# Performance work log

Measured on AMD Instinct MI355X. Metric: run time of the kernel, lower is better.

## Reference

```python
import math
import numpy as np
import jax
import jax.numpy as jnp
from jax import lax

D_MODEL = 1024
BATCH = 2
SEQ = 8192
DEPTH = 2

CTX_LEN = 256
GRID_W = 64
N_EVEN = (DEPTH + 1) // 2
N_ODD = DEPTH // 2

SSD_HEADS = 16
SSD_HEAD_DIM = 64
SSD_WIDTH = SSD_HEADS * SSD_HEAD_DIM
SSD_GROUPS = 2
SSD_STATE = 128
SSD_CHUNK = 128
CONV_K = 5
CONV_CH = SSD_WIDTH + 2 * SSD_GROUPS * SSD_STATE

GLA_HEADS = 4
GLA_KEY_DIM = 128
GLA_VAL_DIM = 256
GLA_K = GLA_HEADS * GLA_KEY_DIM
GLA_V = GLA_HEADS * GLA_VAL_DIM
GLA_RANK = 16
GLA_GATE_NORMALIZER = 16.0
GLA_CHUNK = 64

E_SPLITS = (SSD_WIDTH, CONV_CH, 2 * SSD_HEADS, GLA_K, GLA_K, GLA_V, GLA_V, 2 * GLA_RANK)
E_IN = SSD_WIDTH + CONV_CH + 2 * SSD_HEADS + 2 * GLA_K + 2 * GLA_V + 2 * GLA_RANK
E_MIX = SSD_WIDTH + GLA_V

ATT_HEADS = 16
ATT_KV_HEADS = 4
ATT_GROUP = ATT_HEADS // ATT_KV_HEADS
ATT_HEAD_DIM = 128
ATT_W = ATT_HEADS * ATT_HEAD_DIM
ATT_KV_W = ATT_KV_HEADS * ATT_HEAD_DIM
WINDOW = 128
ATT_BLOCK = 128
ROPE_BASE = 10000.0
ROPE_FREQS = ATT_HEAD_DIM // 4
O_IN = 2 * ATT_KV_W + 2 * ATT_W
NORM_EPS = 1e-6


def rms_norm(t, g):
    tf = t.astype(jnp.float32)
    y = tf * lax.rsqrt(jnp.mean(tf * tf, axis=-1, keepdims=True) + NORM_EPS)
    return (y * g.astype(jnp.float32)).astype(t.dtype)


def split_cols(t, sizes):
    idx = np.cumsum(np.array(sizes))[:-1].tolist()
    return jnp.split(t, idx, axis=-1)


def _flip(t):
    return jnp.flip(t, axis=1)


def adaln(cvec, w, b):
    mod = (jnp.dot(jax.nn.silu(cvec), w) + b)[:, None, :]
    return jnp.split(mod, 3, axis=-1)


def centered_dwconv(t, w, b):
    half = (w.shape[0] - 1) // 2
    out = lax.conv_general_dilated(t, w.astype(t.dtype)[:, None, :], window_strides=(1,), padding=[(half, half)],
                                   dimension_numbers=('NWC', 'WIO', 'NWC'), feature_group_count=t.shape[-1])
    return out + b.astype(t.dtype)


def ssd_scan(xs, dt, a, bm, cm, init):
    bsz, seq, _, hd = xs.shape
    T = SSD_CHUNK
    nc = seq // T
    G, R, N = SSD_GROUPS, SSD_HEADS // SSD_GROUPS, SSD_STATE
    xdt = (xs * dt[..., None]).reshape(bsz, nc, T, G, R, hd)
    cs = jnp.cumsum((dt * a).reshape(bsz, nc, T, G, R), axis=2)
    bm = bm.reshape(bsz, nc, T, G, N)
    cm = cm.reshape(bsz, nc, T, G, N)
    incl = jnp.tril(jnp.ones((T, T), bool))[:, :, None, None]
    seg = jnp.exp(jnp.where(incl, cs[:, :, :, None] - cs[:, :, None, :], -jnp.inf))
    cb = jnp.einsum('bcign,bcjgn->bcijg', cm, bm)
    y_diag = jnp.einsum('bcijg,bcijgr,bcjgrp->bcigrp', cb, seg, xdt)
    u = jnp.einsum('bctgn,bctgr,bctgrp->bcgrpn', bm, jnp.exp(cs[:, :, -1:] - cs), xdt)
    chunk_decay = jnp.exp(cs[:, :, -1])

    def step(state, inp):
        d, uc = inp
        return d[..., None, None] * state + uc, state

    final, starts = lax.scan(step, init, (jnp.moveaxis(chunk_decay, 1, 0), jnp.moveaxis(u, 1, 0)))
    starts = jnp.moveaxis(starts, 0, 1)
    y_off = jnp.einsum('bcign,bcigr,bcgrpn->bcigrp', cm, jnp.exp(cs), starts)
    return (y_diag + y_off).reshape(bsz, seq, SSD_HEADS, hd), final


def ssd_mixer(z, xbc, dt_raw, conv_w, conv_b, dt_bias, a_log, d_skip, norm_g, init):
    bsz, seq, _ = z.shape
    xbc = jax.nn.silu(centered_dwconv(xbc, conv_w, conv_b))
    xs, bm, cm = split_cols(xbc, (SSD_WIDTH, SSD_GROUPS * SSD_STATE, SSD_GROUPS * SSD_STATE))
    xs = xs.reshape(bsz, seq, SSD_HEADS, SSD_HEAD_DIM)
    bm = bm.reshape(bsz, seq, SSD_GROUPS, SSD_STATE)
    cm = cm.reshape(bsz, seq, SSD_GROUPS, SSD_STATE)
    dt = jax.nn.softplus(dt_raw.reshape(bsz, seq, 2, SSD_HEADS) + dt_bias.astype(jnp.float32))
    a = -jnp.exp(a_log.astype(jnp.float32))
    y_f, fin_f = ssd_scan(xs, dt[:, :, 0], a[0], bm, cm, init[0])
    y_b, fin_b = ssd_scan(_flip(xs), _flip(dt[:, :, 1]), a[1], _flip(bm), _flip(cm), init[1])
    y = y_f + _flip(y_b) + d_skip.astype(jnp.float32)[:, None] * xs
    gsz = SSD_WIDTH // SSD_GROUPS
    y = y.reshape(bsz, seq, SSD_GROUPS, gsz) * jax.nn.silu(z).reshape(bsz, seq, SSD_GROUPS, gsz)
    y = rms_norm(y, norm_g.reshape(SSD_GROUPS, gsz))
    return y.reshape(bsz, seq, SSD_WIDTH), (fin_f, fin_b)


def gla_scan(q, k, v, lg, init):
    bsz, seq, nh, dk = q.shape
    dv = v.shape[-1]
    T = GLA_CHUNK
    nc = seq // T
    q = q.reshape(bsz, nc, T, nh, dk) * (dk ** -0.5)
    k = k.reshape(bsz, nc, T, nh, dk)
    v = v.reshape(bsz, nc, T, nh, dv)
    cs = jnp.cumsum(lg.reshape(bsz, nc, T, nh, dk), axis=2)
    q_dec = q * jnp.exp(cs)
    att = jnp.einsum('bcihd,bcjhd->bchij', q_dec, k * jnp.exp(-cs))
    att = jnp.where(jnp.tril(jnp.ones((T, T), bool)), att, 0.0)
    o_intra = jnp.einsum('bchij,bcjhe->bcihe', att, v)
    u = jnp.einsum('bcthd,bcthe->bchde', k * jnp.exp(cs[:, :, -1:] - cs), v)
    chunk_decay = jnp.exp(cs[:, :, -1])

    def step(state, inp):
        d, uc = inp
        return d[..., None] * state + uc, state

    final, starts = lax.scan(step, init, (jnp.moveaxis(chunk_decay, 1, 0), jnp.moveaxis(u, 1, 0)))
    starts = jnp.moveaxis(starts, 0, 1)
    o_inter = jnp.einsum('bcthd,bchde->bcthe', q_dec, starts)
    return (o_intra + o_inter).reshape(bsz, seq, nh, dv), final


def gla_mixer(q, k, v, g, g_lr, gate_w, gate_b, norm_g, init):
    bsz, seq, _ = q.shape
    lr = g_lr.reshape(bsz, seq, 2, GLA_RANK)
    logits = jnp.einsum('bldr,drk->bldk', lr, gate_w.astype(jnp.float32)) + gate_b.astype(jnp.float32)
    lg = (jax.nn.log_sigmoid(logits) / GLA_GATE_NORMALIZER).reshape(bsz, seq, 2, GLA_HEADS, GLA_KEY_DIM)
    qh = q.reshape(bsz, seq, GLA_HEADS, GLA_KEY_DIM)
    kh = k.reshape(bsz, seq, GLA_HEADS, GLA_KEY_DIM)
    vh = v.reshape(bsz, seq, GLA_HEADS, GLA_VAL_DIM)
    o_f, fin_f = gla_scan(qh, kh, vh, lg[:, :, 0], init[0])
    o_b, fin_b = gla_scan(_flip(qh), _flip(kh), _flip(vh), _flip(lg[:, :, 1]), init[1])
    o = rms_norm(o_f + _flip(o_b), norm_g.reshape(GLA_HEADS, GLA_VAL_DIM)).reshape(bsz, seq, GLA_V)
    return o * jax.nn.silu(g), (fin_f, fin_b)


def even_layer(x, xc, c, c_ctx, norm_g, mod_w, mod_b, w_in, conv_w, conv_b, dt_bias, a_log, d_skip,
               ssd_norm, gla_gate_w, gla_gate_b, gla_norm, w_out, update_ctx):
    f32 = jnp.float32

    def branch_inputs(stream, cvec):
        shift, scale, gate = adaln(cvec, mod_w, mod_b)
        h = rms_norm(stream, norm_g) * (1 + scale) + shift
        return [p.astype(f32) for p in split_cols(jnp.dot(h, w_in), E_SPLITS)], gate

    def mixers(parts, ssd_init, gla_init):
        z, xbc, dt_raw, q, k, v, g, g_lr = parts
        y_ssd, ssd_fin = ssd_mixer(z, xbc, dt_raw, conv_w, conv_b, dt_bias, a_log, d_skip, ssd_norm, ssd_init)
        y_gla, gla_fin = gla_mixer(q, k, v, g, g_lr, gla_gate_w, gla_gate_b, gla_norm, gla_init)
        return jnp.concatenate([y_ssd, y_gla], axis=-1), ssd_fin, gla_fin

    bsz = x.shape[0]
    ssd0 = jnp.zeros((bsz, SSD_GROUPS, SSD_HEADS // SSD_GROUPS, SSD_HEAD_DIM, SSD_STATE), f32)
    gla0 = jnp.zeros((bsz, GLA_HEADS, GLA_KEY_DIM, GLA_VAL_DIM), f32)
    ctx_parts, ctx_gate = branch_inputs(xc, c_ctx[None])
    y_c, ssd_fin, gla_fin = mixers(ctx_parts, (ssd0, ssd0), (gla0, gla0))
    lat_parts, lat_gate = branch_inputs(x, c)
    y, _, _ = mixers(lat_parts, ssd_fin, gla_fin)
    x = x + (lat_gate * jnp.dot(y, w_out)).astype(x.dtype)
    if update_ctx:
        xc = xc + (ctx_gate * jnp.dot(y_c, w_out)).astype(xc.dtype)
    return x, xc


def axial_rope_tables(seq):
    rows = seq // GRID_W
    row = jnp.repeat(jnp.arange(rows, dtype=jnp.float32), GRID_W)
    col = jnp.tile(jnp.arange(GRID_W, dtype=jnp.float32), rows)
    inv = 1.0 / (ROPE_BASE ** (jnp.arange(ROPE_FREQS, dtype=jnp.float32) / ROPE_FREQS))
    ang = jnp.stack([row[:, None] * inv, col[:, None] * inv], axis=1)
    return jnp.cos(ang), jnp.sin(ang)


def apply_axial_rope(t, cos, sin):
    bsz, seq, nh, dh = t.shape
    t = t.reshape(bsz, seq, nh, 2, 2, ROPE_FREQS)
    t1, t2 = t[..., 0, :], t[..., 1, :]
    cs = cos[None, :, None]
    sn = sin[None, :, None]
    return jnp.stack([t1 * cs - t2 * sn, t2 * cs + t1 * sn], axis=-2).reshape(bsz, seq, nh, dh)


def _heads(t, n):
    return t.reshape(t.shape[0], t.shape[1], n, ATT_HEAD_DIM)


def band_blocks(t, nb):
    tp = jnp.pad(t, ((0, 0), (ATT_BLOCK, ATT_BLOCK), (0, 0), (0, 0)))
    tp = tp.reshape(t.shape[0], nb + 2, ATT_BLOCK, t.shape[2], t.shape[3])
    return jnp.concatenate([tp[:, :-2], tp[:, 1:-1], tp[:, 2:]], axis=2)


def band_mask(nb, seq):
    qpos = jnp.arange(nb)[:, None] * ATT_BLOCK + jnp.arange(ATT_BLOCK)[None]
    kpos = (jnp.arange(nb)[:, None] - 1) * ATT_BLOCK + jnp.arange(3 * ATT_BLOCK)[None]
    inside = (kpos >= 0) & (kpos < seq)
    return (jnp.abs(qpos[:, :, None] - kpos[:, None, :]) <= WINDOW) & inside[:, None, :]


def attend_with_sink(qb, key_sets, sink):
    scores = []
    for k, _, mask in key_sets:
        spec = 'bnqhgd,bnkhd->bnhgqk' if k.ndim == 5 else 'bnqhgd,bkhd->bnhgqk'
        s = jnp.einsum(spec, qb, k)
        if mask is not None:
            s = jnp.where(mask[None, :, None, None], s, -jnp.inf)
        scores.append(s)
    sink_l = sink.reshape(ATT_KV_HEADS, ATT_GROUP)[None, None, :, :, None, None]
    m = sink_l
    for s in scores:
        m = jnp.maximum(m, jnp.max(s, axis=-1, keepdims=True))
    denom = jnp.exp(sink_l - m)[..., 0]
    out = 0.0
    for s, (_, v, _) in zip(scores, key_sets):
        p = jnp.exp(s - m)
        denom = denom + jnp.sum(p, axis=-1)
        spec = 'bnhgqk,bnkhd->bnqhgd' if v.ndim == 5 else 'bnhgqk,bkhd->bnqhgd'
        out = out + jnp.einsum(spec, p, v)
    return out / jnp.moveaxis(denom, -1, 2)[..., None]


def odd_layer(x, xc, c, c_ctx, norm_g, mod_w, mod_b, w_in, q_norm, k_norm, sink, w_out, update_ctx):
    f32 = jnp.float32
    bsz, seq, _ = x.shape
    n_ctx = xc.shape[1]
    scale = ATT_HEAD_DIM ** -0.5
# ... rest of the reference not shown
```

## Files before the change

kernel.hip:

```cpp
#include <hip/hip_runtime.h>
#include <hip/hip_cooperative_groups.h>
#include <stdint.h>
#include <math.h>
#include <cstdio>
namespace cg = cooperative_groups;
#ifndef PROBE_SKIP
#define PROBE_SKIP 0
#endif
#ifndef PROBE_MASK
#define PROBE_MASK 0u
#endif

typedef unsigned short bf16_t;
#define DEV __device__ __forceinline__

DEV float bf2f(bf16_t v) { return __uint_as_float(((unsigned)v) << 16); }
typedef float f32x2_t __attribute__((ext_vector_type(2))); typedef __bf16 bf16x2_t __attribute__((ext_vector_type(2)));
DEV unsigned pk2(float lo, float hi) { const f32x2_t v = {lo, hi}; const bf16x2_t b = __builtin_convertvector(v, bf16x2_t); return __builtin_bit_cast(unsigned, b); }
DEV bf16_t f2bf(float f) { return (bf16_t)(pk2(f, 0.f) & 0xffffu); }
DEV float fexp(float x) { return __builtin_amdgcn_exp2f(x * 1.4426950408889634f); }
DEV float siluf(float x) { return x / (1.f + fexp(-x)); }
DEV float silu_fast(float x) { return x * __builtin_amdgcn_rcpf(1.f + fexp(-x)); }
DEV float softplusf(float x) { return x > 20.f ? x : log1pf(fexp(x)); }
DEV float logsigmoidf(float x) { return fminf(x, 0.f) - log1pf(fexp(-fabsf(x))); }
// ... 162 lines not shown
        f32x4 gv[2][2];
#pragma unroll
        for (int bj = 0; bj < 2; ++bj)
#pragma unroll
            for (int n = 0; n < 2; ++n) gv[bj][n] = *(const f32x4*)(gate + col0 + bj * HALF + n * 16);
#pragma unroll
        for (int ai = 0; ai < 2; ++ai)
#pragma unroll
            for (int m = 0; m < 4; ++m) { const size_t off = (size_t)(u.pm * BM + ai * HALF + wr * 64 + m * 16 + fr) * 1024 + col0;
#pragma unroll
                for (int bj = 0; bj < 2; ++bj)
#pragma unroll
                    for (int n = 0; n < 2; ++n) { const f32x4 r = *(const f32x4*)(res + off + bj * HALF + n * 16); const f32x4 ov_ = r + gv[bj][n] * acc[ai][bj][m][n]; if (do_store) *(f32x4*)(out + off + bj * HALF + n * 16) = ov_; } }
    }
};
template <class Epi, class Sched, bool ALIGN_EPI = false, bool SP2 = false>
__device__ __forceinline__ void gemm_phase(PG8_LAS unsigned char* lds, const Gemm g, const Sched& S, const Epi& E) {
    const int tid = threadIdx.x, wid = __builtin_amdgcn_readfirstlane(tid >> 6), lane = tid & 63, wr = wid >> 2, wc = wid & 3, fr = lane & 15, fq = lane >> 4;
    const int K = g.K, nt = K / BK;
    unsigned voffA[2], voffB[2];
#pragma unroll
    for (int i = 0; i < 2; ++i) { int R, C; stage_rc(tid * 16 + i * 8192, R, C); const int Rb = Epi::PERM ? ((R & ~31) + perm32(R & 31)) : R;
        voffA[i] = (unsigned)(R * K + C) * 2u; voffB[i] = (unsigned)(Rb * K + C) * 2u; }
    const size_t kstep = (size_t)(BK * 2);
    const size_t hstep = (size_t)HALF * K * 2;
    const size_t tstep = 2 * hstep;
    const unsigned ldsw = (unsigned)wid * 1024u;
    const int aoff = lds_byte(wr * 64 + fr, fq * 8), boff = lds_byte(wc * 32 + fr, fq * 8);
#define PG8_SA(b, h) (((b) * 2 + (h)) * HTB)
#define PG8_SB(b, h) ((4 + (b) * 2 + (h)) * HTB)
#define PG8_STAGE(bufoff, gbase, voff) do { _Pragma("unroll") for (int _i = 0; _i < 2; ++_i) \
        __builtin_amdgcn_global_load_lds((const unsigned*)((const char*)(gbase) + (voff)[_i]), (PG8_LAS unsigned*)(lds + (bufoff) + ldsw + _i * 8192), 16, 0, 0); } while (0)
// ... 24 lines not shown
        if (wr == 1) PG8_BAR;
        PG8_WAIT_V(2); PG8_BAR;
        PG8_STAGE(PG8_SB(1, 0), cB + kstep, voffB); PG8_STAGE(PG8_SA(1, 0), cA + kstep, voffA); PG8_STAGE(PG8_SB(1, 1), cB + hstep + kstep, voffB);
        PG8_WAIT_V(6); PG8_BAR;
    } else {
        PG8_STAGE(PG8_SB(0, 0), cB, voffB); PG8_STAGE(PG8_SA(0, 0), cA, voffA); PG8_STAGE(PG8_SB(0, 1), cB + hstep, voffB); PG8_STAGE(PG8_SA(0, 1), cA + hstep, voffA);
        if (wr == 1) PG8_BAR;
        PG8_WAIT_V(4); PG8_BAR;
        PG8_STAGE(PG8_SB(1, 0), cB + kstep, voffB); PG8_STAGE(PG8_SA(1, 0), cA + kstep, voffA); PG8_STAGE(PG8_SB(1, 1), cB + hstep + kstep, voffB);
        PG8_WAIT_V(6); PG8_BAR;
    }
    for (;;) {
        const bool has_next = S.next(ui + 1, nxt);
        const char* nA = has_next ? (const char*)g.A + (size_t)nxt.pm * tstep : cA; const char* nB = has_next ? (const char*)g.Bt + (size_t)nxt.pn * tstep : cB;
        for (int t = 0; t < nt; t += 2) {
            const bool last = (t == nt - 2);
            const char* a1 = cA + (size_t)(t + 1) * kstep;
            const char* a2 = last ? nA : cA + (size_t)(t + 2) * kstep; const char* b2 = last ? nB : cB + (size_t)(t + 2) * kstep;
            const char* a3 = a2 + kstep; const char* b3 = b2 + kstep;
            if (last && has_next) S.a_ready(nxt);
            if constexpr (SP2) {
            PG8_LDB(B0, 0, 0); PG8_LDB(B1, 0, 1); PG8_SCHED; PG8_LDA(At, 0, 0); PG8_STAGE(PG8_SA(1, 1), a1 + hstep, voffA);
            PG8_WAIT_V(8); PG8_WAIT_L(0); PG8_BAR; PG8_MMA(0, 0, At, B0); PG8_MMA(0, 1, At, B1); PG8_BAR; PG8_SCHED;
            PG8_LDA(At, 0, 1); PG8_STAGE(PG8_SB(0, 0), b2, voffB); PG8_STAGE(PG8_SB(0, 1), b2 + hstep, voffB); PG8_STAGE(PG8_SA(0, 0), a2, voffA);
            PG8_WAIT_V(8); PG8_WAIT_L(0); PG8_BAR; PG8_MMA(1, 0, At, B0); PG8_MMA(1, 1, At, B1); PG8_BAR; PG8_SCHED;
            PG8_LDB(B0, 1, 0); PG8_LDB(B1, 1, 1); PG8_SCHED; PG8_LDA(At, 1, 0); PG8_STAGE(PG8_SA(0, 1), a2 + hstep, voffA);
            PG8_WAIT_V(8); PG8_WAIT_L(0); PG8_BAR; PG8_MMA(0, 0, At, B0); PG8_MMA(0, 1, At, B1); PG8_BAR; PG8_SCHED;
            PG8_LDA(At, 1, 1); PG8_STAGE(PG8_SB(1, 0), b3, voffB); PG8_STAGE(PG8_SB(1, 1), b3 + hstep, voffB); PG8_STAGE(PG8_SA(1, 0), a3, voffA);
            PG8_WAIT_V(8); PG8_WAIT_L(0); PG8_BAR; PG8_MMA(1, 0, At, B0); PG8_MMA(1, 1, At, B1); PG8_BAR; PG8_SCHED;
            } else {
// ... 62 lines not shown
  for (int o = 1; o < 64; o <<= 1) v += __shfl_xor(v, o);
  return v;
}

DEV int w1_dest_row(int n) {
  if (n < 1024) return n;
  if (n < 2560) return 2048 + (n - 1024);
  if (n < 2592) return 5632 + (n - 2560);
  if (n < 3104) return 3584 + (n - 2592);
  if (n < 3616) return 4096 + (n - 3104);
  if (n < 4640) return 4608 + (n - 3616);
  if (n < 5664) return 1024 + (n - 4640);
  return n;
}
DEV int qk_pos(int d) { const int a = d >> 6, s = (d >> 5) & 1, f = d & 31; return 32 * (2 * a + (f >> 4)) + 8 * ((f >> 2) & 3) + 4 * s + (f & 3); }
DEV void transpose_item(const float* W, int K, int N, int k0, int n0, bf16_t* WT, int drow0, LAS float* scr, int lane, int headbase = -1) {
#pragma unroll 8
  for (int i = 0; i < 32; ++i) { const int kk = 2 * i + (lane >> 5); scr[kk * 33 + (lane & 31)] = W[(size_t)(k0 + kk) * N + n0 + (lane & 31)]; }
  LDS_WAIT(); asm volatile("" ::: "memory");
  const int c = lane & 7;
#pragma unroll
  for (int j = 0; j < 4; ++j) { const int n = (lane >> 3) + 8 * j; const LAS float* s = scr + (8 * c) * 33 + n;
    v4u o; o.x = pk2(s[0 * 33], s[1 * 33]); o.y = pk2(s[2 * 33], s[3 * 33]); o.z = pk2(s[4 * 33], s[5 * 33]); o.w = pk2(s[6 * 33], s[7 * 33]);
    const int drow = headbase >= 0 ? headbase + qk_pos((n0 & 127) + n) : drow0 + n;
    *(v4u*)(WT + (size_t)drow * K + k0 + 8 * c) = o; }
  LDS_WAIT(); asm volatile("" ::: "memory");
}
DEV void prologue_phase(const Params& p, LAS unsigned char* lds) {
  const int tid = threadIdx.x, lane = tid & 63, wave = tid >> 6;
  unsigned char* ws = p.ws;
  float* MOD = (float*)(ws + WS_MOD);
  {
    LAS float* sc = (LAS float*)lds;
    LAS float* part = (LAS float*)(lds + 12288);
    for (int i = tid; i < 3072; i += 512) { const int v = i >> 10, k = i & 1023; const float cv = v < 2 ? p.in[1][v * 1024 + k] : p.in[3][k]; sc[i] = siluf(cv); }
    __syncthreads();
    for (int task = blockIdx.x; task < 192; task += gridDim.x) {
      const int l = task / 96, n0 = (task % 96) * 32; const float* w = l ? p.in[19] : p.in[5]; const float* bb = l ? p.in[20] : p.in[6];
// ... 16 lines not shown
    for (int i = blockIdx.x * 512 + tid; i < (E_INP - E_IN) * 1024 * 2 / 16; i += gridDim.x * 512) z[i] = zero; }
  __syncthreads();
  {
    LAS float* scr = (LAS float*)(lds + wave * 16384);
    const int gw = blockIdx.x * NWAVES + wave, NGW = gridDim.x * NWAVES;
    constexpr int I1 = 16 * 178;
    for (int it = gw; it < I1; it += NGW) { const int kb = it / 178, nb = it % 178; transpose_item(p.in[7], 1024, E_IN, 64 * kb, 32 * nb, (bf16_t*)(ws + WS_W1T), w1_dest_row(32 * nb), scr, lane); }
  }
}
DEV void late_weights(const Params& p, LAS unsigned char* lds, int vblock, int nvblocks) {
  const int lane = threadIdx.x & 63, wave = threadIdx.x >> 6; unsigned char* ws = p.ws;
  LAS float* scr = (LAS float*)(lds + wave * 16384);
  constexpr int I2 = 32 * 32, I3 = 16 * 160, I4 = 32 * 32;
  for (int it = vblock * NWAVES + wave; it < I2 + I3 + I4; it += nvblocks * NWAVES) {
    int r = it;
    if (r < I2) { const int kb = r / 32, nb = r % 32; transpose_item(p.in[17], 2048, 1024, 64 * kb, 32 * nb, (bf16_t*)(ws + WS_W2T), 32 * nb, scr, lane); continue; } r -= I2;
    if (r < I3) { const int kb = r / 160, nb = r % 160, n0 = 32 * nb; const bool qk = n0 < 512 || (n0 >= 1024 && n0 < 3072);
      transpose_item(p.in[21], 1024, O_IN, 64 * kb, n0, (bf16_t*)(ws + WS_W3T), n0, scr, lane, qk ? (n0 & ~127) : -1); continue; } r -= I3;
    { const int kb = r / 32, nb = r % 32; transpose_item(p.in[25], 2048, 1024, 64 * kb, 32 * nb, (bf16_t*)(ws + WS_W4T), 32 * nb, scr, lane); }
  }
}
DEV void prep_phase(const float* xlat, const float* xctx, const float* g, const float* mod, bf16_t* H) {
  const int lane = threadIdx.x & 63, wave = threadIdx.x >> 6, NW = gridDim.x * NWAVES;
  for (int row = blockIdx.x * NWAVES + wave; row < MA; row += 2 * NW) {
    const int row2 = row + NW; const bool has2 = row2 < MA;
    const float* s0 = row < ML ? xlat + (size_t)row * D : xctx + (size_t)(row - ML) * D;
    const float* s1 = has2 ? (row2 < ML ? xlat + (size_t)row2 * D : xctx + (size_t)(row2 - ML) * D) : s0;
    f32x4 v0[4], v1[4]; float ss0 = 0.f, ss1 = 0.f;
#pragma unroll
    for (int j = 0; j < 4; ++j) { v0[j] = *(const f32x4*)(s0 + 4 * lane + 256 * j); v1[j] = *(const f32x4*)(s1 + 4 * lane + 256 * j); }
#pragma unroll
// ... 12 lines not shown
}
template <class F> DEV void small_gemm(const bf16_t* A, int lda, const bf16_t* Bt, int ldb, int K, int Mrows, int Ncols, F f) {
  const int lane = threadIdx.x & 63, wid = threadIdx.x >> 6, mt = wid >> 2, nt = wid & 3, r = lane & 15, q = lane >> 4;
  const int ntn = Ncols / 64, ntasks = (Mrows / 32) * ntn;
  for (int task = blockIdx.x; task < ntasks; task += gridDim.x) {
    const int row0 = (task / ntn) * 32 + mt * 16, col0 = (task % ntn) * 64 + nt * 16;
    const bf16_t* ap = A + (size_t)(row0 + r) * lda + 8 * q; const bf16_t* bp = Bt + (size_t)(col0 + r) * ldb + 8 * q;
    f32x4 acc = {0.f, 0.f, 0.f, 0.f};
#pragma unroll 8
    for (int k = 0; k < K; k += 32) { const bf16x8 a = *(const bf16x8*)(ap + k), b = *(const bf16x8*)(bp + k); acc = __builtin_amdgcn_mfma_f32_16x16x32_bf16(a, b, acc, 0, 0, 0); }
#pragma unroll
    for (int j = 0; j < 4; ++j) f(row0 + q * 4 + j, col0 + r, acc[j]);
  }
}

template <class F> DEV void small_gemm_splitk(const bf16_t* A, int lda, const bf16_t* Bt, int ldb, int K, int Mrows, int Ncols, LAS unsigned char* lds, F f) {
  const int tid = threadIdx.x, lane = tid & 63, wid = tid >> 6, r = lane & 15, q = lane >> 4;
  LAS float* red = (LAS float*)lds;
  const int ntn = Ncols / 64, ntasks = (Mrows / 32) * ntn, kw = K / 8;
  for (int task = virt_block(); task < ntasks; task += gridDim.x) {
    const int row0 = (task / ntn) * 32, col0 = (task % ntn) * 64;
    const bf16_t* ap = A + (size_t)(row0 + r) * lda + wid * kw + 8 * q; const bf16_t* bp = Bt + (size_t)(col0 + r) * ldb + wid * kw + 8 * q;
    f32x4 acc[2][4];
#pragma unroll
    for (int mt = 0; mt < 2; ++mt)
#pragma unroll
      for (int nt = 0; nt < 4; ++nt) acc[mt][nt] = (f32x4){0.f, 0.f, 0.f, 0.f};
#pragma unroll 4
    for (int k = 0; k < kw; k += 32) {
      bf16x8 a[2], b[4];
#pragma unroll
      for (int mt = 0; mt < 2; ++mt) a[mt] = *(const bf16x8*)(ap + (size_t)(16 * mt) * lda + k);
#pragma unroll
      for (int nt = 0; nt < 4; ++nt) b[nt] = *(const bf16x8*)(bp + (size_t)(16 * nt) * ldb + k);
#pragma unroll
      for (int mt = 0; mt < 2; ++mt)
#pragma unroll
        for (int nt = 0; nt < 4; ++nt) acc[mt][nt] = __builtin_amdgcn_mfma_f32_16x16x32_bf16(a[mt], b[nt], acc[mt][nt], 0, 0, 0);
    }
    __syncthreads();
#pragma unroll
    for (int mt = 0; mt < 2; ++mt)
#pragma unroll
      for (int nt = 0; nt < 4; ++nt)
#pragma unroll
        for (int j = 0; j < 4; ++j) red[wid * 2048 + (16 * mt + 4 * q + j) * 64 + 16 * nt + r] = acc[mt][nt][j];
    __syncthreads();
#pragma unroll
    for (int o = 0; o < 4; ++o) { const int e = tid + 512 * o; float s = 0.f;
#pragma unroll
      for (int w = 0; w < 8; ++w) s += red[w * 2048 + e];
      f(row0 + (e >> 6), col0 + (e & 63), s); }
  }
}

DEV void qknorm_phase(bf16_t* Q1, bf16_t* K1, const float* qn, const float* kn, const float* rope, bool wr) {
  const int lane = threadIdx.x & 63, wave = threadIdx.x >> 6, hl = lane >> 4, d0 = (lane & 15) * 8;
  const float scale = 0.08838834764831845f * 1.4426950408889634f;
  float gq[8], gk[8];
#pragma unroll
  for (int e = 0; e < 8; ++e) { gq[e] = qn[d0 + e] * scale; gk[e] = kn[d0 + e]; }
  const int ax = d0 >> 6, sgn = (d0 >> 5) & 1, f0 = d0 & 31;
  for (int row = blockIdx.x * NWAVES + wave; row < MA; row += gridDim.x * NWAVES) {
    const bool lat = row < ML;
    v4u raw[5];
    raw[0] = *(const v4u*)(K1 + (size_t)row * 512 + hl * 128 + d0);
    if (lat) {
// ... 499 lines not shown
    float S0 = 0.f, S1 = 0.f, S2 = 0.f, S3 = 0.f;
#define SCAN_GC(s) (!dir ? ((s) < 2 ? 128 + 2 * b + (s) : b * 64 + ((s) - 2)) : ((s) < 2 ? 128 + 2 * b + (1 - (s)) : b * 64 + (65 - (s))))
    for (int s0 = 0; s0 < 66; s0 += 6) {
      unsigned long long u[6]; f32x4 dec[6];
#pragma unroll
      for (int q = 0; q < 6; ++q) { const int gc = SCAN_GC(s0 + q); u[q] = *(const unsigned long long*)(ST + (((size_t)gc * 4 + h) * 2 + dir) * 32768 + e4 * 4); dec[q] = *(const f32x4*)(GDEC + ((gc * 4 + h) * 2 + dir) * 128 + d0); }
#pragma unroll
      for (int q = 0; q < 6; ++q) { const int gc = SCAN_GC(s0 + q);
        if (wr) *(unsigned long long*)(ST + (((size_t)gc * 4 + h) * 2 + dir) * 32768 + e4 * 4) = (unsigned long long)pk2(S0, S1) | ((unsigned long long)pk2(S2, S3) << 32);
        const unsigned lo = (unsigned)u[q], hi = (unsigned)(u[q] >> 32);
        S0 = dec[q].x * S0 + __uint_as_float(lo << 16); S1 = dec[q].y * S1 + __uint_as_float(lo & 0xffff0000u); S2 = dec[q].z * S2 + __uint_as_float(hi << 16); S3 = dec[q].w * S3 + __uint_as_float(hi & 0xffff0000u); }
    }
#undef SCAN_GC
  }
}
DEV void gla_o_phase(const bf16_t* Q0, const bf16_t* K0, const bf16_t* V0, const h16_t* GCSL, const h16_t* GCSC, const bf16_t* ST, const float* gla_norm, const float* SSQ, const float* ssd_norm, bf16_t* Y0, LAS unsigned char* lds, bool wr) {
  constexpr int VP = 272, KP = 136;
  LAS bf16_t* Vs = (LAS bf16_t*)lds; LAS bf16_t* Kd = (LAS bf16_t*)(lds + 128 * VP * 2);
  const int tid = threadIdx.x, lane = tid & 63, wid = tid >> 6, r = lane & 15, Qd = lane >> 4;
  const float scale = 0.08838834764831845f;
  for (int task = virt_block(); task < NCH * 4; task += gridDim.x) {
    const int gc = task >> 2, h = task & 3; const size_t r0 = (size_t)gc * 128;
    __syncthreads();
#pragma unroll
    for (int i = 0; i < 8; ++i) { const int cid = tid + 512 * i, row = cid >> 5, ch = cid & 31; *(LAS v4u*)(Vs + row * VP + ch * 8) = *(const v4u*)(V0 + (r0 + row) * 1024 + h * 256 + ch * 8); }
#pragma unroll
    for (int i = 0; i < 4; ++i) { const int cid = tid + 512 * i, t = cid >> 4, ch = cid & 15;
      const v4u kv = *(const v4u*)(K0 + (r0 + t) * 512 + h * 128 + ch * 8);
      const float kf[8] = {__uint_as_float(kv.x << 16), __uint_as_float(kv.x & 0xffff0000u), __uint_as_float(kv.y << 16), __uint_as_float(kv.y & 0xffff0000u), __uint_as_float(kv.z << 16), __uint_as_float(kv.z & 0xffff0000u), __uint_as_float(kv.w << 16), __uint_as_float(kv.w & 0xffff0000u)};
#pragma unroll
      for (int dir = 0; dir < 2; ++dir) {
// ... 46 lines not shown
#pragma unroll
          for (int ks = 0; ks < 4; ++ks) { const bf16x8 kfr = *(const LAS bf16x8*)(Kb + (16 * t + r) * KP + 32 * ks + 8 * Qd); c = __builtin_amdgcn_mfma_f32_16x16x32_bf16(kfr, qd[ks], c, 0, 0, 0); }
          float pv[4];
#pragma unroll
          for (int jj = 0; jj < 4; ++jj) { const int j = 16 * t + 4 * Qd + jj; const bool ok = dir ? (j >= i) : (j <= i); pv[jj] = ok ? c[jj] : 0.f; }
          const unsigned w0 = pk2(pv[0], pv[1]), w1 = pk2(pv[2], pv[3]);
          pa[tt * 4 + 0] = (short)(w0 & 0xffff); pa[tt * 4 + 1] = (short)(w0 >> 16); pa[tt * 4 + 2] = (short)(w1 & 0xffff); pa[tt * 4 + 3] = (short)(w1 >> 16); }
#pragma unroll
        for (int et = 0; et < 16; ++et) {
          const s16x4 lo = tr_read(Vs + (32 * k2 + 4 * Qd + (r >> 2)) * VP + 16 * et + 4 * (r & 3));
          const s16x4 hi = tr_read(Vs + (32 * k2 + 16 + 4 * Qd + (r >> 2)) * VP + 16 * et + 4 * (r & 3));
          const bf16x8 vf = (bf16x8){lo[0], lo[1], lo[2], lo[3], hi[0], hi[1], hi[2], hi[3]};
          o[et] = __builtin_amdgcn_mfma_f32_16x16x32_bf16(pa, vf, o[et], 0, 0, 0); }
      }
    }
#pragma unroll
    for (int jj = 0; jj < 4; ++jj) { float ss = 0.f;
#pragma unroll
      for (int et = 0; et < 16; ++et) ss += o[et][jj] * o[et][jj];
      ss += __shfl_xor(ss, 1); ss += __shfl_xor(ss, 2); ss += __shfl_xor(ss, 4); ss += __shfl_xor(ss, 8);
      const float rstd = rsqrtf(ss * (1.f / 256.f) + EPS);
      const size_t yo = (r0 + 16 * wid + 4 * Qd + jj) * 2048 + 1024 + h * 256 + r;
#pragma unroll
      for (int et = 0; et < 16; ++et) { const bf16_t ov_ = f2bf(o[et][jj] * rstd * gla_norm[h * 256 + 16 * et + r] * bf2f(Y0[yo + 16 * et])); if (wr) Y0[yo + 16 * et] = ov_; } }
    { const int g = h >> 1, c0 = g * 512 + (h & 1) * 256;
#pragma unroll
      for (int q = 0; q < 8; ++q) { const int cid = tid + 512 * q, row = cid >> 5, ch = cid & 31; const size_t rr = r0 + row;
        const float rstd = rsqrtf((SSQ[(rr * 2 + g) * 2] + SSQ[(rr * 2 + g) * 2 + 1]) * (1.f / 512.f) + EPS);
        bf16_t* yp = Y0 + rr * 2048 + c0 + ch * 8; const v4u yv = *(const v4u*)yp; const f32x4 g0 = *(const f32x4*)(ssd_norm + c0 + ch * 8), g1 = *(const f32x4*)(ssd_norm + c0 + ch * 8 + 4);
        v4u ov; ov.x = pk2(__uint_as_float(yv.x << 16) * rstd * g0.x, __uint_as_float(yv.x & 0xffff0000u) * rstd * g0.y); ov.y = pk2(__uint_as_float(yv.y << 16) * rstd * g0.z, __uint_as_float(yv.y & 0xffff0000u) * rstd * g0.w);
        ov.z = pk2(__uint_as_float(yv.z << 16) * rstd * g1.x, __uint_as_float(yv.z & 0xffff0000u) * rstd * g1.y); ov.w = pk2(__uint_as_float(yv.w << 16) * rstd * g1.z, __uint_as_float(yv.w & 0xffff0000u) * rstd * g1.w);
        if (wr) *(v4u*)yp = ov; } }
  }
}

typedef __attribute__((address_space(1))) unsigned gu32;
#define RLX_AGENT __ATOMIC_RELAXED, __HIP_MEMORY_SCOPE_AGENT
#define XB_TMO      128
#define XB_XCNT(j)  (256  + 64 * (j))
#define XB_XSUB(j)  (1280 + 64 * (j))
#define XB_XGEN(j)  (2304 + 64 * (j))
#define XB_TOP      3328
#define XB_TOPGEN   3392
#define XCD_BAR_WORDS 3456
#define XB_SPIN_CAP (1u << 18)

__device__ __forceinline__ unsigned xb_ld(unsigned* p)              { return __hip_atomic_load(p, __ATOMIC_RELAXED, __HIP_MEMORY_SCOPE_AGENT); }
// ... 72 lines not shown
  PH(0, prologue_phase(p, lds))
  PH(1, prep_phase(p.in[0], p.in[2], p.in[4], MOD, H0))
  PH(2, {
    pg8::Gemm g{H0, (const bf16_t*)(ws + WS_W1T), MA, E_INP, D}; pg8::StaticOrder S; S.init(MA, E_INP, gridDim.x, (int)blockIdx.x);
    pg8::EpiProj0 E{(bf16_t*)(ws + WS_Y0), (bf16_t*)(ws + WS_XBC), (bf16_t*)(ws + WS_Q0), (bf16_t*)(ws + WS_K0), (bf16_t*)(ws + WS_V0), (float*)(ws + WS_DTLR)};
    pg8::gemm_phase<pg8::EpiProj0, pg8::StaticOrder, true, true>(lds, g, S, E); })
  PH(3, ssd_prep_phase((const bf16_t*)(ws + WS_XBC), p.in[8], p.in[9], (bf16_t*)p.out, (const float*)(ws + WS_DTLR), p.in[10], p.in[11], (float*)((char*)p.out + DO_SDT), (float*)((char*)p.out + DO_SCS), (float*)(ws + WS_SDEC)))
  PH(4, { ssd_u_phase((const bf16_t*)p.out, (const float*)((char*)p.out + DO_SDT), (const float*)((char*)p.out + DO_SCS), (bf16_t*)(ws + WS_STATE), lds);
    { const int nbusy = (NCH * 4) % (int)gridDim.x, nfree = (int)gridDim.x - nbusy;
      const int vb_ = virt_block(); if (vb_ >= nbusy || nfree <= 0) { __syncthreads(); late_weights(p, lds, nfree > 0 ? vb_ - nbusy : vb_, nfree > 0 ? nfree : (int)gridDim.x); } } })
  PH(5, ssd_scan_phase((bf16_t*)(ws + WS_STATE), (const float*)(ws + WS_SDEC), wr))
  PH(6, { ssd_y_phase((const bf16_t*)p.out, (const float*)((char*)p.out + DO_SDT), (const float*)((char*)p.out + DO_SCS), (const bf16_t*)(ws + WS_STATE), p.in[12], (bf16_t*)(ws + WS_Y0), (float*)(ws + WS_SSQ), lds, wr);
    if (wr) gla_cs_phase((const float*)(ws + WS_DTLR), p.in[14], p.in[15], (h16_t*)ws, (h16_t*)p.out, (float*)(ws + WS_GDEC), lds, (unsigned*)(ws + WS_CTL) + CW_CSQ); })
  PH(8, gla_u_phase((const bf16_t*)(ws + WS_K0), (const bf16_t*)(ws + WS_V0), (const h16_t*)ws, (const h16_t*)p.out, (bf16_t*)(ws + WS_STATE), lds))
  PH(9, gla_scan_phase((bf16_t*)(ws + WS_STATE), (const float*)(ws + WS_GDEC), wr))
  PH(10, gla_o_phase((const bf16_t*)(ws + WS_Q0), (const bf16_t*)(ws + WS_K0), (const bf16_t*)(ws + WS_V0), (const h16_t*)ws, (const h16_t*)p.out, (const bf16_t*)(ws + WS_STATE), p.in[16], (const float*)(ws + WS_SSQ), p.in[13], (bf16_t*)(ws + WS_Y0), lds, wr))
  PH(11, {
    pg8::Gemm g{(const bf16_t*)(ws + WS_Y0), (const bf16_t*)(ws + WS_W2T), ML, D, 2048}; pg8::StaticOrder S; S.init(ML, D, gridDim.x, (int)blockIdx.x);
    pg8::EpiResid E{p.in[0], X1, MOD, true};
    pg8::gemm_phase<pg8::EpiResid, pg8::StaticOrder, true, true>(lds, g, S, E);
    const float* ctx = p.in[2]; float* XC1 = (float*)(ws + WS_XC1); const float* gate = MOD + 2 * 3072 + 2048;
    small_gemm_splitk((const bf16_t*)(ws + WS_Y0) + (size_t)ML * 2048, 2048, (const bf16_t*)(ws + WS_W2T), 2048, 2048, MC, D, lds,
               [=](int m, int n, float v) { XC1[(size_t)m * D + n] = ctx[(size_t)m * D + n] + gate[n] * v; }); })
  PH(12, prep_phase(X1, (const float*)(ws + WS_XC1), p.in[18], MOD + 3 * 3072, (bf16_t*)(ws + WS_H1)))
  PH(13, {
    pg8::Gemm g{(const bf16_t*)(ws + WS_H1), (const bf16_t*)(ws + WS_W3T), ML, O_IN, D}; pg8::StaticOrder S; S.init(ML, O_IN, gridDim.x, (int)blockIdx.x);
    pg8::EpiProj1 E{(bf16_t*)(ws + WS_K1), (bf16_t*)(ws + WS_V1), (bf16_t*)(ws + WS_Q1), (bf16_t*)(ws + WS_G1), p.in[22], p.in[23], (const float*)(ws + WS_ROPE), (LAS float*)(lds + 131072)};
    pg8::gemm_phase<pg8::EpiProj1, pg8::StaticOrder, true, true>(lds, g, S, E);
    bf16_t* K1 = (bf16_t*)(ws + WS_K1); bf16_t* V1 = (bf16_t*)(ws + WS_V1);
    small_gemm_splitk((const bf16_t*)(ws + WS_H1) + (size_t)ML * D, D, (const bf16_t*)(ws + WS_W3T), D, D, MC, 1024, lds,
               [=](int m, int n, float v) { if (n < 512) K1[(size_t)(ML + m) * 512 + n] = f2bf(v); else V1[(size_t)(ML + m) * 512 + (n - 512)] = f2bf(v); }); })
  PH(15, attn_phase((bf16_t*)(ws + WS_Q1), (const bf16_t*)(ws + WS_K1), (const bf16_t*)(ws + WS_V1), (const bf16_t*)(ws + WS_G1), p.in[24], p.in[22], p.in[23], lds, wr))
  PH(16, {
    pg8::Gemm g{(const bf16_t*)(ws + WS_Q1), (const bf16_t*)(ws + WS_W4T), ML, D, 2048}; pg8::StaticOrder S; S.init(ML, D, gridDim.x, (int)blockIdx.x);
    pg8::EpiResid E{X1, p.out, MOD + 3 * 3072, wr};
    pg8::gemm_phase<pg8::EpiResid, pg8::StaticOrder, true, true>(lds, g, S, E); })
#undef PH
#undef IN
#undef SEAM
}
extern "C" void kernel_launch(void* const* d_in, const int* in_sizes, int n_in, void* d_out, int out_size, void* d_ws, size_t ws_size, hipStream_t stream) {
  static int grid_blocks = 0;
  if (!grid_blocks) {
    int dev = 0, cus = 0, per_cu = 0;
    hipGetDevice(&dev);
    hipDeviceGetAttribute(&cus, hipDeviceAttributeMultiprocessorCount, dev);
// ... 18 lines not shown
```

Before: 1.145 ms.

## Fold SSD group RMS-norm into output GEMM via weight and row scaling

Removes the separate SSD gated-norm rewrite pass over Y0 in the GLA output phase. The ssd_norm gain is folded into the transposed W2 weights, and the per-row, per-group rsqrt is applied inside the out-projection GEMM by rescaling the accumulator at the K-group boundaries (ratio trick at t=8, final scale at t=16) and in the split-K path. The GLA output epilogue is also restaged through LDS for vectorized global stores, and K/V bf16 stores are packed in pairs. The risks are extra accumulator multiplies, an added barrier and nops, and rounding differences because the norm is now applied after the bf16 matmul inputs.

```diff
diff --git a/kernel.hip b/kernel.hip
--- a/kernel.hip
+++ b/kernel.hip
@@ -200,8 +200,8 @@
                     for (int n = 0; n < 2; ++n) { const f32x4 r = *(const f32x4*)(res + off + bj * HALF + n * 16); const f32x4 ov_ = r + gv[bj][n] * acc[ai][bj][m][n]; if (do_store) *(f32x4*)(out + off + bj * HALF + n * 16) = ov_; } }
     }
 };
-template <class Epi, class Sched, bool ALIGN_EPI = false, bool SP2 = false>
-__device__ __forceinline__ void gemm_phase(PG8_LAS unsigned char* lds, const Gemm g, const Sched& S, const Epi& E) {
+template <class Epi, class Sched, bool ALIGN_EPI = false, bool SP2 = false, bool RS = false>
+__device__ __forceinline__ void gemm_phase(PG8_LAS unsigned char* lds, const Gemm g, const Sched& S, const Epi& E, const PG8_LAS float* rs = nullptr) {
     const int tid = threadIdx.x, wid = __builtin_amdgcn_readfirstlane(tid >> 6), lane = tid & 63, wr = wid >> 2, wc = wid & 3, fr = lane & 15, fq = lane >> 4;
     const int K = g.K, nt = K / BK;
     unsigned voffA[2], voffB[2];
@@ -256,6 +256,15 @@
         const bool has_next = S.next(ui + 1, nxt);
         const char* nA = has_next ? (const char*)g.A + (size_t)nxt.pm * tstep : cA; const char* nB = has_next ? (const char*)g.Bt + (size_t)nxt.pn * tstep : cB;
         for (int t = 0; t < nt; t += 2) {
+            if constexpr (RS) { if (t == 8 || t == 16) { const int sel = (t == 16);
+#pragma unroll
+                for (int ai = 0; ai < 2; ++ai)
+#pragma unroll
+                    for (int m = 0; m < 4; ++m) { const float sc = rs[(ai * HALF + wr * 64 + m * 16 + fr) * 2 + sel];
+#pragma unroll
+                        for (int bj = 0; bj < 2; ++bj)
+#pragma unroll
+                            for (int n = 0; n < 2; ++n) acc[ai][bj][m][n] = acc[ai][bj][m][n] * sc; } } }
             const bool last = (t == nt - 2);
             const char* a1 = cA + (size_t)(t + 1) * kstep;
             const char* a2 = last ? nA : cA + (size_t)(t + 2) * kstep; const char* b2 = last ? nB : cB + (size_t)(t + 2) * kstep;
@@ -348,14 +357,15 @@
   return n;
 }
 DEV int qk_pos(int d) { const int a = d >> 6, s = (d >> 5) & 1, f = d & 31; return 32 * (2 * a + (f >> 4)) + 8 * ((f >> 2) & 3) + 4 * s + (f & 3); }
-DEV void transpose_item(const float* W, int K, int N, int k0, int n0, bf16_t* WT, int drow0, LAS float* scr, int lane, int headbase = -1) {
+DEV void transpose_item(const float* W, int K, int N, int k0, int n0, bf16_t* WT, int drow0, LAS float* scr, int lane, int headbase = -1, const float* kscale = nullptr) {
 #pragma unroll 8
   for (int i = 0; i < 32; ++i) { const int kk = 2 * i + (lane >> 5); scr[kk * 33 + (lane & 31)] = W[(size_t)(k0 + kk) * N + n0 + (lane & 31)]; }
   LDS_WAIT(); asm volatile("" ::: "memory");
   const int c = lane & 7;
 #pragma unroll
   for (int j = 0; j < 4; ++j) { const int n = (lane >> 3) + 8 * j; const LAS float* s = scr + (8 * c) * 33 + n;
-    v4u o; o.x = pk2(s[0 * 33], s[1 * 33]); o.y = pk2(s[2 * 33], s[3 * 33]); o.z = pk2(s[4 * 33], s[5 * 33]); o.w = pk2(s[6 * 33], s[7 * 33]);
+    f32x4 k0s = {1.f, 1.f, 1.f, 1.f}, k1s = k0s; if (kscale) { k0s = *(const f32x4*)(kscale + k0 + 8 * c); k1s = *(const f32x4*)(kscale + k0 + 8 * c + 4); }
+    v4u o; o.x = pk2(s[0 * 33] * k0s.x, s[1 * 33] * k0s.y); o.y = pk2(s[2 * 33] * k0s.z, s[3 * 33] * k0s.w); o.z = pk2(s[4 * 33] * k1s.x, s[5 * 33] * k1s.y); o.w = pk2(s[6 * 33] * k1s.z, s[7 * 33] * k1s.w);
     const int drow = headbase >= 0 ? headbase + qk_pos((n0 & 127) + n) : drow0 + n;
     *(v4u*)(WT + (size_t)drow * K + k0 + 8 * c) = o; }
   LDS_WAIT(); asm volatile("" ::: "memory");
@@ -402,7 +412,8 @@
   constexpr int I2 = 32 * 32, I3 = 16 * 160, I4 = 32 * 32;
   for (int it = vblock * NWAVES + wave; it < I2 + I3 + I4; it += nvblocks * NWAVES) {
     int r = it;
-    if (r < I2) { const int kb = r / 32, nb = r % 32; transpose_item(p.in[17], 2048, 1024, 64 * kb, 32 * nb, (bf16_t*)(ws + WS_W2T), 32 * nb, scr, lane); continue; } r -= I2;
+    if (r < I2) { const int kb = r / 32, nb = r % 32; transpose_item(p.in[17], 2048, 1024, 64 * kb, 32 * nb, (bf16_t*)(ws + WS_W2T), 32 * nb, scr, lane, -1, kb < 16 ? p.in[13] : nullptr); continue; }
+    r -= I2;
     if (r < I3) { const int kb = r / 160, nb = r % 160, n0 = 32 * nb; const bool qk = n0 < 512 || (n0 >= 1024 && n0 < 3072);
       transpose_item(p.in[21], 1024, O_IN, 64 * kb, n0, (bf16_t*)(ws + WS_W3T), n0, scr, lane, qk ? (n0 & ~127) : -1); continue; } r -= I3;
     { const int kb = r / 32, nb = r % 32; transpose_item(p.in[25], 2048, 1024, 64 * kb, 32 * nb, (bf16_t*)(ws + WS_W4T), 32 * nb, scr, lane); }
@@ -445,12 +456,13 @@
   }
 }
 
-template <class F> DEV void small_gemm_splitk(const bf16_t* A, int lda, const bf16_t* Bt, int ldb, int K, int Mrows, int Ncols, LAS unsigned char* lds, F f) {
+template <class F> DEV void small_gemm_splitk(const bf16_t* A, int lda, const bf16_t* Bt, int ldb, int K, int Mrows, int Ncols, LAS unsigned char* lds, const float* ssq  , F f) {
   const int tid = threadIdx.x, lane = tid & 63, wid = tid >> 6, r = lane & 15, q = lane >> 4;
   LAS float* red = (LAS float*)lds;
   const int ntn = Ncols / 64, ntasks = (Mrows / 32) * ntn, kw = K / 8;
   for (int task = virt_block(); task < ntasks; task += gridDim.x) {
     const int row0 = (task / ntn) * 32, col0 = (task % ntn) * 64;
+    asm volatile("s_waitcnt vmcnt(0)" ::: "memory");
     const bf16_t* ap = A + (size_t)(row0 + r) * lda + wid * kw + 8 * q; const bf16_t* bp = Bt + (size_t)(col0 + r) * ldb + wid * kw + 8 * q;
     f32x4 acc[2][4];
 #pragma unroll
@@ -475,13 +487,15 @@
 #pragma unroll
       for (int nt = 0; nt < 4; ++nt)
 #pragma unroll
-        for (int j = 0; j < 4; ++j) red[wid * 2048 + (16 * mt + 4 * q + j) * 64 + 16 * nt + r] = acc[mt][nt][j];
+        for (int j = 0; j < 4; ++j) { const int rl = 16 * mt + 4 * q + j; float sc = 1.f;
+          if (ssq && wid < 4) { const float* sp = ssq + ((size_t)(row0 + rl) * 2 + (wid >> 1)) * 2; sc = rsqrtf((sp[0] + sp[1]) * (1.f / 512.f) + EPS); }
+          red[wid * 2048 + rl * 64 + 16 * nt + r] = acc[mt][nt][j] * sc; }
     __syncthreads();
 #pragma unroll
     for (int o = 0; o < 4; ++o) { const int e = tid + 512 * o; float s = 0.f;
 #pragma unroll
       for (int w = 0; w < 8; ++w) s += red[w * 2048 + e];
-      f(row0 + (e >> 6), col0 + (e & 63), s); }
+      f(row0 + (e >> 6), col0 + (e & 63), s, __shfl_xor(s, 1)); }
   }
 }
 
@@ -1011,7 +1025,7 @@
 #undef SCAN_GC
   }
 }
-DEV void gla_o_phase(const bf16_t* Q0, const bf16_t* K0, const bf16_t* V0, const h16_t* GCSL, const h16_t* GCSC, const bf16_t* ST, const float* gla_norm, const float* SSQ, const float* ssd_norm, bf16_t* Y0, LAS unsigned char* lds, bool wr) {
+DEV void gla_o_phase(const bf16_t* Q0, const bf16_t* K0, const bf16_t* V0, const h16_t* GCSL, const h16_t* GCSC, const bf16_t* ST, const float* gla_norm, bf16_t* Y0, LAS unsigned char* lds, bool wr) {
   constexpr int VP = 272, KP = 136;
   LAS bf16_t* Vs = (LAS bf16_t*)lds; LAS bf16_t* Kd = (LAS bf16_t*)(lds + 128 * VP * 2);
   const int tid = threadIdx.x, lane = tid & 63, wid = tid >> 6, r = lane & 15, Qd = lane >> 4;
@@ -1088,23 +1102,36 @@
           o[et] = __builtin_amdgcn_mfma_f32_16x16x32_bf16(pa, vf, o[et], 0, 0, 0); }
       }
     }
-#pragma unroll
-    for (int jj = 0; jj < 4; ++jj) { float ss = 0.f;
-#pragma unroll
-      for (int et = 0; et < 16; ++et) ss += o[et][jj] * o[et][jj];
-      ss += __shfl_xor(ss, 1); ss += __shfl_xor(ss, 2); ss += __shfl_xor(ss, 4); ss += __shfl_xor(ss, 8);
-      const float rstd = rsqrtf(ss * (1.f / 256.f) + EPS);
-      const size_t yo = (r0 + 16 * wid + 4 * Qd + jj) * 2048 + 1024 + h * 256 + r;
-#pragma unroll
-      for (int et = 0; et < 16; ++et) { const bf16_t ov_ = f2bf(o[et][jj] * rstd * gla_norm[h * 256 + 16 * et + r] * bf2f(Y0[yo + 16 * et])); if (wr) Y0[yo + 16 * et] = ov_; } }
-    { const int g = h >> 1, c0 = g * 512 + (h & 1) * 256;
-#pragma unroll
-      for (int q = 0; q < 8; ++q) { const int cid = tid + 512 * q, row = cid >> 5, ch = cid & 31; const size_t rr = r0 + row;
-        const float rstd = rsqrtf((SSQ[(rr * 2 + g) * 2] + SSQ[(rr * 2 + g) * 2 + 1]) * (1.f / 512.f) + EPS);
-        bf16_t* yp = Y0 + rr * 2048 + c0 + ch * 8; const v4u yv = *(const v4u*)yp; const f32x4 g0 = *(const f32x4*)(ssd_norm + c0 + ch * 8), g1 = *(const f32x4*)(ssd_norm + c0 + ch * 8 + 4);
-        v4u ov; ov.x = pk2(__uint_as_float(yv.x << 16) * rstd * g0.x, __uint_as_float(yv.x & 0xffff0000u) * rstd * g0.y); ov.y = pk2(__uint_as_float(yv.y << 16) * rstd * g0.z, __uint_as_float(yv.y & 0xffff0000u) * rstd * g0.w);
-        ov.z = pk2(__uint_as_float(yv.z << 16) * rstd * g1.x, __uint_as_float(yv.z & 0xffff0000u) * rstd * g1.y); ov.w = pk2(__uint_as_float(yv.w << 16) * rstd * g1.z, __uint_as_float(yv.w & 0xffff0000u) * rstd * g1.w);
-        if (wr) *(v4u*)yp = ov; } }
+    asm volatile("s_nop 15\n\ts_nop 15\n\ts_nop 15\n\ts_nop 15" ::: "memory");
+    __syncthreads();
+    { constexpr int GP = 264;
+      LAS bf16_t* stg = (LAS bf16_t*)lds + wid * (16 * GP);
+      float gn_[16];
+#pragma unroll
+      for (int et = 0; et < 16; ++et) gn_[et] = gla_norm[h * 256 + 16 * et + r];
+#pragma unroll
+      for (int jj = 0; jj < 4; ++jj) { float ss = 0.f;
+#pragma unroll
+        for (int et = 0; et < 16; ++et) ss += o[et][jj] * o[et][jj];
+        ss += __shfl_xor(ss, 1); ss += __shfl_xor(ss, 2); ss += __shfl_xor(ss, 4); ss += __shfl_xor(ss, 8);
+        const float rstd = rsqrtf(ss * (1.f / 256.f) + EPS);
+        LAS bf16_t* srow = stg + (4 * Qd + jj) * GP;
+#pragma unroll
+        for (int e = 0; e < 8; ++e) { const float a0 = o[2 * e][jj] * rstd * gn_[2 * e], a1 = o[2 * e + 1][jj] * rstd * gn_[2 * e + 1];
+          const float p0 = __shfl_xor(a0, 1), p1 = __shfl_xor(a1, 1);
+          const unsigned w = (r & 1) ? pk2(p1, a1) : pk2(a0, p0); const int col = (r & 1) ? 16 * (2 * e + 1) + r - 1 : 16 * (2 * e) + r;
+          *(LAS unsigned*)(srow + col) = w; } }
+      LDS_WAIT(); asm volatile("" ::: "memory");
+#pragma unroll
+      for (int q = 0; q < 8; ++q) { const int c = lane + 64 * q, rowl = c >> 5, ch = c & 31;
+        bf16_t* gp = Y0 + (r0 + 16 * wid + rowl) * 2048 + 1024 + h * 256 + ch * 8;
+        const v4u ov = *(const LAS v4u*)(stg + rowl * GP + ch * 8), gv = *(const v4u*)gp;
+        v4u w; w.x = pk2(__uint_as_float(ov.x << 16) * __uint_as_float(gv.x << 16), __uint_as_float(ov.x & 0xffff0000u) * __uint_as_float(gv.x & 0xffff0000u));
+        w.y = pk2(__uint_as_float(ov.y << 16) * __uint_as_float(gv.y << 16), __uint_as_float(ov.y & 0xffff0000u) * __uint_as_float(gv.y & 0xffff0000u));
+        w.z = pk2(__uint_as_float(ov.z << 16) * __uint_as_float(gv.z << 16), __uint_as_float(ov.z & 0xffff0000u) * __uint_as_float(gv.z & 0xffff0000u));
+        w.w = pk2(__uint_as_float(ov.w << 16) * __uint_as_float(gv.w << 16), __uint_as_float(ov.w & 0xffff0000u) * __uint_as_float(gv.w & 0xffff0000u));
+        if (wr) *(v4u*)gp = w; }
+      LDS_WAIT(); asm volatile("" ::: "memory"); }
   }
 }
 
@@ -1207,22 +1234,29 @@
     if (wr) gla_cs_phase((const float*)(ws + WS_DTLR), p.in[14], p.in[15], (h16_t*)ws, (h16_t*)p.out, (float*)(ws + WS_GDEC), lds, (unsigned*)(ws + WS_CTL) + CW_CSQ); })
   PH(8, gla_u_phase((const bf16_t*)(ws + WS_K0), (const bf16_t*)(ws + WS_V0), (const h16_t*)ws, (const h16_t*)p.out, (bf16_t*)(ws + WS_STATE), lds))
   PH(9, gla_scan_phase((bf16_t*)(ws + WS_STATE), (const float*)(ws + WS_GDEC), wr))
-  PH(10, gla_o_phase((const bf16_t*)(ws + WS_Q0), (const bf16_t*)(ws + WS_K0), (const bf16_t*)(ws + WS_V0), (const h16_t*)ws, (const h16_t*)p.out, (const bf16_t*)(ws + WS_STATE), p.in[16], (const float*)(ws + WS_SSQ), p.in[13], (bf16_t*)(ws + WS_Y0), lds, wr))
+  PH(10, gla_o_phase((const bf16_t*)(ws + WS_Q0), (const bf16_t*)(ws + WS_K0), (const bf16_t*)(ws + WS_V0), (const h16_t*)ws, (const h16_t*)p.out, (const bf16_t*)(ws + WS_STATE), p.in[16], (bf16_t*)(ws + WS_Y0), lds, wr))
   PH(11, {
     pg8::Gemm g{(const bf16_t*)(ws + WS_Y0), (const bf16_t*)(ws + WS_W2T), ML, D, 2048}; pg8::StaticOrder S; S.init(ML, D, gridDim.x, (int)blockIdx.x);
+    const float* SSQ = (const float*)(ws + WS_SSQ);
+    LAS float* rs = (LAS float*)(lds + 131072);
+    { pg8::Unit u0; if (S.next(0, u0) && threadIdx.x < 256) { const size_t row = (size_t)u0.pm * 256 + threadIdx.x;
+        const float r0 = rsqrtf((SSQ[(row * 2 + 0) * 2] + SSQ[(row * 2 + 0) * 2 + 1]) * (1.f / 512.f) + EPS), r1 = rsqrtf((SSQ[(row * 2 + 1) * 2] + SSQ[(row * 2 + 1) * 2 + 1]) * (1.f / 512.f) + EPS);
+        rs[threadIdx.x * 2] = r0 / r1; rs[threadIdx.x * 2 + 1] = r1; } }
+    __syncthreads();
     pg8::EpiResid E{p.in[0], X1, MOD, true};
-    pg8::gemm_phase<pg8::EpiResid, pg8::StaticOrder, true, true>(lds, g, S, E);
+    pg8::gemm_phase<pg8::EpiResid, pg8::StaticOrder, true, true, true>(lds, g, S, E, rs);
     const float* ctx = p.in[2]; float* XC1 = (float*)(ws + WS_XC1); const float* gate = MOD + 2 * 3072 + 2048;
-    small_gemm_splitk((const bf16_t*)(ws + WS_Y0) + (size_t)ML * 2048, 2048, (const bf16_t*)(ws + WS_W2T), 2048, 2048, MC, D, lds,
-               [=](int m, int n, float v) { XC1[(size_t)m * D + n] = ctx[(size_t)m * D + n] + gate[n] * v; }); })
+    small_gemm_splitk((const bf16_t*)(ws + WS_Y0) + (size_t)ML * 2048, 2048, (const bf16_t*)(ws + WS_W2T), 2048, 2048, MC, D, lds, SSQ + (size_t)ML * 4,
+               [=](int m, int n, float v, float) { XC1[(size_t)m * D + n] = ctx[(size_t)m * D + n] + gate[n] * v; }); })
   PH(12, prep_phase(X1, (const float*)(ws + WS_XC1), p.in[18], MOD + 3 * 3072, (bf16_t*)(ws + WS_H1)))
   PH(13, {
     pg8::Gemm g{(const bf16_t*)(ws + WS_H1), (const bf16_t*)(ws + WS_W3T), ML, O_IN, D}; pg8::StaticOrder S; S.init(ML, O_IN, gridDim.x, (int)blockIdx.x);
     pg8::EpiProj1 E{(bf16_t*)(ws + WS_K1), (bf16_t*)(ws + WS_V1), (bf16_t*)(ws + WS_Q1), (bf16_t*)(ws + WS_G1), p.in[22], p.in[23], (const float*)(ws + WS_ROPE), (LAS float*)(lds + 131072)};
     pg8::gemm_phase<pg8::EpiProj1, pg8::StaticOrder, true, true>(lds, g, S, E);
     bf16_t* K1 = (bf16_t*)(ws + WS_K1); bf16_t* V1 = (bf16_t*)(ws + WS_V1);
-    small_gemm_splitk((const bf16_t*)(ws + WS_H1) + (size_t)ML * D, D, (const bf16_t*)(ws + WS_W3T), D, D, MC, 1024, lds,
-               [=](int m, int n, float v) { if (n < 512) K1[(size_t)(ML + m) * 512 + n] = f2bf(v); else V1[(size_t)(ML + m) * 512 + (n - 512)] = f2bf(v); }); })
+    small_gemm_splitk((const bf16_t*)(ws + WS_H1) + (size_t)ML * D, D, (const bf16_t*)(ws + WS_W3T), D, D, MC, 1024, lds, nullptr,
+               [=](int m, int n, float v, float vn) { if (n & 1) return; const unsigned w = pk2(v, vn);
+                 if (n < 512) *(unsigned*)(K1 + (size_t)(ML + m) * 512 + n) = w; else *(unsigned*)(V1 + (size_t)(ML + m) * 512 + (n - 512)) = w; }); })
   PH(15, attn_phase((bf16_t*)(ws + WS_Q1), (const bf16_t*)(ws + WS_K1), (const bf16_t*)(ws + WS_V1), (const bf16_t*)(ws + WS_G1), p.in[24], p.in[22], p.in[23], lds, wr))
   PH(16, {
     pg8::Gemm g{(const bf16_t*)(ws + WS_Q1), (const bf16_t*)(ws + WS_W4T), ML, D, 2048}; pg8::StaticOrder S; S.init(ML, D, gridDim.x, (int)blockIdx.x);
```

Measured after the change: 1.134 ms. No clear change (-1.0%).
